# Optimization experiments

Hardware: AMD Instinct MI355X
Metric: run time of the kernel (lower is better)

The kernel has to match this reference:

```python
"""Hybrid decoder trunk: 4 layers of a parallel-branch (Griffin-style gated merge) residual block.

Each layer (sandwich RMSNorm around both sub-layers):
  u = RMSNorm_pre(h)
  one combined input projection of u -> [q | k | v | rnn_x | rnn_y | pool | gates]
  branch A: sliding-window (128) GQA with learned per-head sinks, partial rotary, banded blocks
  branch B: Griffin recurrent block: gelu(rnn_y) * RG-LRU(causal depthwise conv4(rnn_x))
  branch C: causal multi-scale pooling (windows 2/4/8/16 per channel group) minus token,
            per-group linear map, per-channel scale
  each branch projected to D_MODEL, merged by per-channel sigmoid gates from u, one output projection
  h = h + RMSNorm_post(mix)
  h = h + RMSNorm_post(SquaredReLU-MLP(RMSNorm_pre(h)))
Input x: (BATCH, SEQ, D_MODEL) float32.  Output: (BATCH, SEQ, D_MODEL).
"""
import jax, jax.numpy as jnp
from jax import lax
import numpy as np

D_MODEL = 1024
BATCH = 8
SEQ = 8192
DEPTH = 4

HEAD_DIM = 64
N_Q_HEADS = 16
N_KV_HEADS = 4
GROUP = N_Q_HEADS // N_KV_HEADS
WINDOW = 128
BLOCK = 128
ROT_DIM = HEAD_DIM // 4
ROPE_THETA = 500000.0
Q_WIDTH = N_Q_HEADS * HEAD_DIM
KV_WIDTH = N_KV_HEADS * HEAD_DIM
D_RNN = 1024
RNN_BLOCKS = 16
RNN_BW = D_RNN // RNN_BLOCKS
CONV_WIDTH = 4
LRU_C = 8.0
POOL_WINDOWS = (2, 4, 8, 16)
N_POOL_GROUPS = len(POOL_WINDOWS)
D_POOL = 1024
POOL_GW = D_POOL // N_POOL_GROUPS
N_BRANCHES = 3
D_FF = 4 * D_MODEL
EPS = 1e-6
NEG_INF = -1e30

D_IN = Q_WIDTH + 2 * KV_WIDTH + 2 * D_RNN + D_POOL + N_BRANCHES * D_MODEL
SPLITS = tuple(np.cumsum([Q_WIDTH, KV_WIDTH, KV_WIDTH, D_RNN, D_RNN, D_POOL]).tolist())


def rms_norm(x, g):
    xf = x.astype(jnp.float32)
    y = xf * lax.rsqrt(jnp.mean(xf * xf, axis=-1, keepdims=True) + EPS)
    return (y * g.astype(jnp.float32)).astype(x.dtype)


def rope_tables(seq):
    inv_freq = ROPE_THETA ** (-jnp.arange(0, ROT_DIM, 2, dtype=jnp.float32) / ROT_DIM)
    ang = jnp.arange(seq, dtype=jnp.float32)[:, None] * inv_freq[None, :]
    return jnp.cos(ang)[:, None, :], jnp.sin(ang)[:, None, :]


def apply_partial_rope(x, cos, sin):
    half = ROT_DIM // 2
    xf = x.astype(jnp.float32)
    x1, x2, rest = xf[..., :half], xf[..., half:ROT_DIM], xf[..., ROT_DIM:]
    out = jnp.concatenate([x1 * cos - x2 * sin, x2 * cos + x1 * sin, rest], axis=-1)
    return out.astype(x.dtype)


def sliding_window_attention(q, k, v, sinks):
    b, s = q.shape[0], q.shape[1]
    nb = s // BLOCK
    qb = q.reshape(b, nb, BLOCK, N_KV_HEADS, GROUP, HEAD_DIM)
    kb = k.reshape(b, nb, BLOCK, N_KV_HEADS, HEAD_DIM)
    vb = v.reshape(b, nb, BLOCK, N_KV_HEADS, HEAD_DIM)
    pad = ((0, 0), (1, 0), (0, 0), (0, 0), (0, 0))
    kcat = jnp.concatenate([jnp.pad(kb[:, :-1], pad), kb], axis=2)
    vcat = jnp.concatenate([jnp.pad(vb[:, :-1], pad), vb], axis=2)
    scores = jnp.einsum('bnqhgd,bnkhd->bnhgqk', qb, kcat).astype(jnp.float32) * (HEAD_DIM ** -0.5)
    qi = jnp.arange(BLOCK)[:, None]
    ki = jnp.arange(2 * BLOCK)[None, :]
    rel = qi + BLOCK - ki
    band = (rel >= 0) & (rel < WINDOW)
    has_prev = (jnp.arange(nb) > 0)[:, None, None]
    valid = band[None] & (has_prev | (ki >= BLOCK)[None])
    scores = jnp.where(valid[None, :, None, None], scores, NEG_INF)
    sink = sinks.astype(jnp.float32).reshape(N_KV_HEADS, GROUP)[None, None, :, :, None, None]
    m = jnp.maximum(jnp.max(scores, axis=-1, keepdims=True), sink)
    p = jnp.exp(scores - m)
    p = p / (jnp.sum(p, axis=-1, keepdims=True) + jnp.exp(sink - m))
    o = jnp.einsum('bnhgqk,bnkhd->bnqhgd', p.astype(v.dtype), vcat)
    return o.reshape(b, s, Q_WIDTH)


def causal_depthwise_conv(x, w, bias):
    s = x.shape[1]
    xp = jnp.pad(x, ((0, 0), (CONV_WIDTH - 1, 0), (0, 0)))
    y = bias
    for tap in range(CONV_WIDTH):
        y = y + xp[:, tap:tap + s] * w[tap]
    return y


def _lru_combine(e1, e2):
    a1, b1 = e1
    a2, b2 = e2
    return a1 * a2, a2 * b1 + b2


def rg_lru(x, w_a, b_a, w_i, b_i, lam):
    b, s, c = x.shape
    xf = x.astype(jnp.float32)
    xb = xf.reshape(b, s, RNN_BLOCKS, RNN_BW)
    r = jax.nn.sigmoid(jnp.einsum('bshi,hij->bshj', xb, w_a.astype(jnp.float32)).reshape(b, s, c) + b_a)
    i = jax.nn.sigmoid(jnp.einsum('bshi,hij->bshj', xb, w_i.astype(jnp.float32)).reshape(b, s, c) + b_i)
    log_a = LRU_C * r * jax.nn.log_sigmoid(lam.astype(jnp.float32))
    a = jnp.exp(log_a)
    u = jnp.sqrt(-jnp.expm1(2.0 * log_a)) * (i * xf)
    _, h = lax.associative_scan(_lru_combine, (a, u), axis=1)
    return h


def multi_scale_pool(p, w_groups, scale):
    b, s, c = p.shape
    pf = p.astype(jnp.float32)
    cs = jnp.cumsum(pf, axis=1)
    t = jnp.arange(s)
    outs = []
    for g, w in enumerate(POOL_WINDOWS):
        sl = slice(g * POOL_GW, (g + 1) * POOL_GW)
        c_g = cs[..., sl]
        lag = jnp.pad(c_g[:, :s - w], ((0, 0), (w, 0), (0, 0)))
        cnt = jnp.minimum(t + 1, w).astype(jnp.float32)[None, :, None]
        outs.append((c_g - lag) / cnt - pf[..., sl])
    pooled = jnp.stack(outs, axis=2)
    mixed = jnp.einsum('bsgi,gij->bsgj', pooled, w_groups.astype(jnp.float32)).reshape(b, s, c)
    return (mixed * scale.astype(jnp.float32)).astype(p.dtype)


def setup_inputs(seed: int = 0) -> dict:
    key = jax.random.key(seed)
    ks = jax.random.split(key, 24)
    f32 = jnp.float32

    def nrm(k, shape, fan_in):
        return jax.random.normal(k, shape, f32) * (fan_in ** -0.5)

    def gain(k, shape):
        return 1.0 + 0.05 * jax.random.normal(k, shape, f32)

    L = DEPTH
    a0 = jax.random.uniform(ks[11], (L, D_RNN), f32, 0.9, 0.999)
    return {
        "x": jax.random.normal(ks[0], (BATCH, SEQ, D_MODEL), f32),
        "norm_mix_pre": gain(ks[1], (L, D_MODEL)),
        "norm_mix_post": gain(ks[2], (L, D_MODEL)),
        "w_in": nrm(ks[3], (L, D_MODEL, D_IN), D_MODEL),
        "attn_sinks": 0.5 * jax.random.normal(ks[4], (L, N_Q_HEADS), f32),
        "w_attn_br": nrm(ks[5], (L, Q_WIDTH, D_MODEL), Q_WIDTH),
        "conv_w": nrm(ks[6], (L, CONV_WIDTH, D_RNN), CONV_WIDTH),
        "conv_b": 0.01 * jax.random.normal(ks[7], (L, D_RNN), f32),
        "w_rg_a": nrm(ks[8], (L, RNN_BLOCKS, RNN_BW, RNN_BW), RNN_BW),
        "b_rg_a": 0.01 * jax.random.normal(ks[9], (L, D_RNN), f32),
        "w_rg_i": nrm(ks[10], (L, RNN_BLOCKS, RNN_BW, RNN_BW), RNN_BW),
        "b_rg_i": 0.01 * jax.random.normal(ks[12], (L, D_RNN), f32),
        "lru_lambda": jnp.log(a0) - jnp.log1p(-a0),
        "w_rnn_br": nrm(ks[13], (L, D_RNN, D_MODEL), D_RNN),
        "w_pool_groups": nrm(ks[14], (L, N_POOL_GROUPS, POOL_GW, POOL_GW), POOL_GW),
        "pool_scale": gain(ks[15], (L, D_POOL)),
        "w_pool_br": nrm(ks[16], (L, D_POOL, D_MODEL), D_POOL),
        "w_out": nrm(ks[17], (L, D_MODEL, D_MODEL), D_MODEL),
        "norm_mlp_pre": gain(ks[18], (L, D_MODEL)),
        "norm_mlp_post": gain(ks[19], (L, D_MODEL)),
        "w_mlp_up": nrm(ks[20], (L, D_MODEL, D_FF), D_MODEL),
        "w_mlp_down": nrm(ks[21], (L, D_FF, D_MODEL), D_FF),
    }


def reference(x, norm_mix_pre, norm_mix_post, w_in, attn_sinks, w_attn_br, conv_w, conv_b,
              w_rg_a, b_rg_a, w_rg_i, b_rg_i, lru_lambda, w_rnn_br, w_pool_groups, pool_scale,
              w_pool_br, w_out, norm_mlp_pre, norm_mlp_post, w_mlp_up, w_mlp_down):
    b, s, _ = x.shape
    cos, sin = rope_tables(s)
    h = x
    for l in range(DEPTH):
        u = rms_norm(h, norm_mix_pre[l])
        proj = u @ w_in[l]
        q, k, v, xr, yr, pp, gt = jnp.split(proj, SPLITS, axis=-1)
        q = apply_partial_rope(q.reshape(b, s, N_Q_HEADS, HEAD_DIM), cos, sin)
        k = apply_partial_rope(k.reshape(b, s, N_KV_HEADS, HEAD_DIM), cos, sin)
        v = v.reshape(b, s, N_KV_HEADS, HEAD_DIM)
        attn_br = sliding_window_attention(q, k, v, attn_sinks[l]) @ w_attn_br[l]
        xc = causal_depthwise_conv(xr, conv_w[l], conv_b[l])
        hr = rg_lru(xc, w_rg_a[l], b_rg_a[l], w_rg_i[l], b_rg_i[l], lru_lambda[l])
        rnn_br = (hr * jax.nn.gelu(yr.astype(jnp.float32))).astype(h.dtype) @ w_rnn_br[l]
        pool_br = multi_scale_pool(pp, w_pool_groups[l], pool_scale[l]) @ w_pool_br[l]
        g = jax.nn.sigmoid(gt.astype(jnp.float32)).reshape(b, s, N_BRANCHES, D_MODEL)
        merged = (g[:, :, 0] * attn_br + g[:, :, 1] * rnn_br + g[:, :, 2] * pool_br).astype(h.dtype)
        mix = merged @ w_out[l]
        h = h + rms_norm(mix, norm_mix_post[l])
        m = rms_norm(h, norm_mlp_pre[l])
        y = jnp.square(jax.nn.relu(m @ w_mlp_up[l])) @ w_mlp_down[l]
        h = h + rms_norm(y, norm_mlp_post[l])
    return h
```

## Files before the change

### kernel.hip

```cpp
#include <hip/hip_runtime.h>
#include <hip/hip_cooperative_groups.h>
#include <cstdio>
#include <cstdint>
#include <cmath>
namespace cg = cooperative_groups;

#define LAS __attribute__((address_space(3)))
#define DI __device__ __forceinline__
typedef unsigned short bf16_t;
typedef short bf16x8 __attribute__((ext_vector_type(8)));
typedef short s16x4 __attribute__((ext_vector_type(4)));
typedef float f32x2 __attribute__((ext_vector_type(2)));
typedef float f32x4 __attribute__((ext_vector_type(4)));
typedef float f32x16 __attribute__((ext_vector_type(16)));
typedef unsigned u32x2 __attribute__((ext_vector_type(2)));
typedef unsigned u32x4 __attribute__((ext_vector_type(4)));
typedef __bf16 bf16x2_t __attribute__((ext_vector_type(2)));

constexpr int D = 1024, SEQ = 8192, BATCH = 8, DEPTH = 4, DIN = 7680, DFF = 4096;
constexpr int NCHUNK = 4, BPC = BATCH / NCHUNK, MC = BPC * SEQ;
constexpr int PC_Q = 0, PC_Y = 1024, PC_P = 2048, PC_K = 3072, PC_V = 3328, PC_X = 3584, PC_G = 4608;
constexpr size_t WO_IN = 0, WO_BR = WO_IN + (size_t)DIN * D, WO_OUT = WO_BR + 3ull * D * D, WO_PG = WO_OUT + (size_t)D * D, WO_UP = WO_PG + 4ull * 256 * 256,
                 WO_DN = WO_UP + (size_t)DFF * D, WO_RA = WO_DN + (size_t)DFF * D, WO_RI = WO_RA + 16ull * 64 * 64, WO_LAYER = WO_RI + 16ull * 64 * 64;
constexpr size_t MiB = 1ull << 20;
constexpr size_t WS_ROPE = 0, WS_W = 3 * MiB, WS_SUMS = 163 * MiB, WS_HB = 164 * MiB, WS_POOLED = 196 * MiB, WS_MERGED = 228 * MiB, WS_PROJ = 260 * MiB, HALF_STRIDE = 337 * MiB,
                 WS_CTL = 838 * MiB, WS_END = 839 * MiB;
constexpr size_t CTL_ZERO_BYTES = 65536;
static_assert(WO_LAYER * 2 * DEPTH <= 160 * MiB, "weights fit");
static_assert((size_t)MC * DIN * 2 == 240 * MiB && WS_PROJ + 240 * MiB <= WS_SUMS + HALF_STRIDE, "proj size");
constexpr size_t PROJ_MIX_OFF = 128 * MiB;
constexpr int LDS_BYTES = 147456;
constexpr float EPS = 1e-6f;
constexpr float LOG2E = 1.4426950408889634f;

DI unsigned pk2(float lo, float hi) { f32x2 v = {lo, hi}; bf16x2_t b = __builtin_convertvector(v, bf16x2_t); return __builtin_bit_cast(unsigned, b); }
DI float bflo(unsigned u) { return __uint_as_float(u << 16); }
DI float bfhi(unsigned u) { return __uint_as_float(u & 0xffff0000u); }
DI float bf1(bf16_t u) { return __uint_as_float(((unsigned)u) << 16); }
DI float wave_sum(float v) {
#pragma unroll
    for (int o = 1; o < 64; o <<= 1) v += __shfl_xor(v, o);
    return v;
}
DI float sigm(float x) { return __builtin_amdgcn_rcpf(1.0f + __builtin_amdgcn_exp2f(-x * LOG2E)); }
DI float gelu_tanh(float y) { const float z = 0.7978845608028654f * (y + 0.044715f * y * y * y); const float t = 1.0f - 2.0f * __builtin_amdgcn_rcpf(1.0f + __builtin_amdgcn_exp2f(2.0f * LOG2E * z)); return 0.5f * y * (1.0f + t); }
#define MFMA32(a, b, c) __builtin_amdgcn_mfma_f32_32x32x16_bf16((a), (b), (c), 0, 0, 0)

namespace pg8 {
constexpr int BM = 256, BK = 64, HALF = 128, HTB = HALF * BK * 2, STAGE_BYTES = 8 * HTB, NXCD = 8, WGM = 8;
__host__ __device__ __forceinline__ int lds_byte(int r, int c) { const int st = (r >> 4) * 2 + (c >> 5), rr = r & 15, cc = c & 31, ob = rr * 64 + cc * 2; return st * 1024 + (ob ^ (((ob >> 9) & 1) << 5)); }
__host__ __device__ __forceinline__ void stage_rc(int b, int& R, int& C) { const int st = b / 1024, sb = b % 1024, swz = sb ^ (((sb >> 9) & 1) << 5); R = (st >> 1) * 16 + swz / 64; C = (st & 1) * 32 + (swz % 64) / 2; }
__host__ __device__ __forceinline__ int perm32(int rho) { const int n = rho >> 4, i = rho & 15; return 8 * (i >> 2) + 4 * n + (i & 3); }

struct Unit { int pm, pn, z; };
enum { EP_BF16 = 0, EP_RELU2 = 1, EP_SCALE = 2, EP_MERGE = 4 };
struct Cfg { const bf16_t* A; const bf16_t* Bt; int lda, ldb, K, N, lz, zA, zB, pnA; };
DI Cfg gemm_cfg(int ph, unsigned char* ws, unsigned char* wg, int l) {
    const bf16_t* Wl = (const bf16_t*)(wg + WS_W) + (size_t)l * WO_LAYER; const bf16_t* proj = (const bf16_t*)(ws + WS_PROJ);
    Cfg c; c.zA = 0; c.zB = 0; c.pnA = 0; c.lda = D; c.ldb = D; c.K = D; c.N = D; c.lz = 4;
    if (ph == 0) { c.A = (const bf16_t*)(ws + WS_HB); c.Bt = Wl + WO_IN; c.N = DIN; }
    else if (ph == 2) { c.A = (const bf16_t*)(ws + WS_POOLED); c.pnA = 256; c.Bt = Wl + WO_PG; c.K = 256; c.ldb = 256; c.lz = 2; }
    else if (ph == 3) { c.A = proj + PC_Q; c.lda = DIN; c.zA = D; c.Bt = Wl + WO_BR; c.zB = D * D; c.K = 3 * D; }
    else if (ph == 4) { c.A = (const bf16_t*)(ws + WS_MERGED); c.Bt = Wl + WO_OUT; }
    else if (ph == 6) { c.A = (const bf16_t*)(ws + WS_HB); c.Bt = Wl + WO_UP; c.N = DFF; }
    else { c.A = proj; c.lda = DFF; c.Bt = Wl + WO_DN; c.K = DFF; c.ldb = DFF; c.lz = 6; }
    return c;
}
struct Sched {
    int nM, nN, nZ, nwg, G, c, nx;
    DI void init(int M, int N, int nZ_, int G_, int c_, int nx_) { nM = M / BM; nN = N / BM; nZ = nZ_; nwg = nM * nN; G = G_; c = c_; nx = nx_; }
    DI bool next(int i, Unit& u) const {
        const int t = i; u.z = 0;
        const long L = (long)t * G + c; if (L >= nwg) return false;
        int wgid = (int)L; { const int q = nwg / nx, r = nwg % nx, xcd = wgid % nx, off = wgid / nx; wgid = (xcd < r ? xcd * (q + 1) : r * (q + 1) + (xcd - r) * q) + off; }
        const int nig = WGM * nN, gid = wgid / nig, fm = gid * WGM, gsz = (nM - fm) < WGM ? (nM - fm) : WGM;
        u.pm = fm + ((wgid % nig) % gsz); u.pn = (wgid % nig) / gsz; return true;
    }
};

DI unsigned ror8(unsigned x) { return (unsigned)__builtin_amdgcn_mov_dpp((int)x, 0x128, 0xf, 0xf, true); }
DI void store_lines(bf16_t* Ob, size_t row, int ldc, int colw, int fr, int fq, const u32x4& w0, const u32x4& w1) {
    const bool lo = (fr & 8) == 0;
    const u32x4 snd = lo ? w1 : w0;
    u32x4 rcv; rcv.x = ror8(snd.x); rcv.y = ror8(snd.y); rcv.z = ror8(snd.z); rcv.w = ror8(snd.w);
    const u32x4 dA = lo ? w0 : rcv, dB = lo ? rcv : w1;
    const int col = colw + 8 * fq + (lo ? 0 : 32);
    __builtin_nontemporal_store(dA, (u32x4*)(Ob + (lo ? row : row - 8) * ldc + col));
    __builtin_nontemporal_store(dB, (u32x4*)(Ob + (lo ? row + 8 : row) * ldc + col));
}
DI void epilogue(const f32x4 (&acc)[2][2][4][2], int ph, unsigned char* ws, const float* pscale, const Unit& u, int wr, int wc, int fr, int fq) {
    const int row0 = u.pm * BM + wr * 64 + fr, colw = u.pn * BM + wc * 64, col0 = colw + 8 * fq;
    const int mode = (ph == 0 || ph == 4 || ph == 7) ? EP_BF16 : ph == 2 ? EP_SCALE : ph == 3 ? EP_MERGE : EP_RELU2;
    bf16_t* Ob = ph == 3 ? (bf16_t*)(ws + WS_MERGED) : (ph == 4 || ph == 7) ? (bf16_t*)(ws + WS_PROJ + PROJ_MIX_OFF) : (bf16_t*)(ws + WS_PROJ) + (ph == 2 ? PC_P : 0);
    const int ldc = (ph == 0 || ph == 2) ? DIN : (ph == 6 ? DFF : D);
    if (mode == EP_BF16 || mode == EP_RELU2) {
        const bool r2 = mode == EP_RELU2;
#pragma unroll
        for (int ai = 0; ai < 2; ++ai)
#pragma unroll
            for (int m = 0; m < 4; ++m) { u32x4 w[2];
#pragma unroll
                for (int bj = 0; bj < 2; ++bj) { f32x4 v0 = acc[ai][bj][m][0], v1 = acc[ai][bj][m][1];
                    if (r2) {
#pragma unroll
                        for (int j = 0; j < 4; ++j) { const float a = fmaxf(v0[j], 0.f), b = fmaxf(v1[j], 0.f); v0[j] = a * a; v1[j] = b * b; } }
                    w[bj].x = pk2(v0[0], v0[1]); w[bj].y = pk2(v0[2], v0[3]); w[bj].z = pk2(v1[0], v1[1]); w[bj].w = pk2(v1[2], v1[3]); }
                store_lines(Ob, (size_t)(row0 + ai * HALF + m * 16), ldc, colw, fr, fq, w[0], w[1]); }
    } else if (mode == EP_SCALE) {
        f32x4 sc[2][2];
#pragma unroll
        for (int bj = 0; bj < 2; ++bj)
#pragma unroll
            for (int n = 0; n < 2; ++n) sc[bj][n] = *(const f32x4*)(pscale + col0 + bj * 32 + 4 * n);
#pragma unroll
        for (int ai = 0; ai < 2; ++ai)
#pragma unroll
            for (int m = 0; m < 4; ++m) { u32x4 w[2];
#pragma unroll
                for (int bj = 0; bj < 2; ++bj) { const f32x4 v0 = acc[ai][bj][m][0] * sc[bj][0], v1 = acc[ai][bj][m][1] * sc[bj][1];
                    w[bj].x = pk2(v0[0], v0[1]); w[bj].y = pk2(v0[2], v0[3]); w[bj].z = pk2(v1[0], v1[1]); w[bj].w = pk2(v1[2], v1[3]); }
                store_lines(Ob, (size_t)(row0 + ai * HALF + m * 16), ldc, colw, fr, fq, w[0], w[1]); }
    } else {
        const bf16_t* gate = (const bf16_t*)(ws + WS_PROJ) + PC_G + 2 * D;
#pragma unroll
        for (int ai = 0; ai < 2; ++ai)
#pragma unroll
            for (int m = 0; m < 4; ++m) { const size_t row = (size_t)(row0 + ai * HALF + m * 16); u32x4 w[2];
#pragma unroll
                for (int bj = 0; bj < 2; ++bj) { const int col = col0 + bj * 32;
                    const u32x4 gw = *(const u32x4*)(gate + row * DIN + col);
                    const float ga[8] = {bflo(gw.x), bfhi(gw.x), bflo(gw.y), bfhi(gw.y), bflo(gw.z), bfhi(gw.z), bflo(gw.w), bfhi(gw.w)};
                    float f[8];
#pragma unroll
                    for (int j = 0; j < 8; ++j) f[j] = __builtin_amdgcn_rcpf(1.0f + __builtin_amdgcn_exp2f(-fmaxf(ga[j], -30.f) * LOG2E));
                    const f32x4 v0 = acc[ai][bj][m][0] * (f32x4){f[0], f[1], f[2], f[3]}, v1 = acc[ai][bj][m][1] * (f32x4){f[4], f[5], f[6], f[7]};
                    w[bj].x = pk2(v0[0], v0[1]); w[bj].y = pk2(v0[2], v0[3]); w[bj].z = pk2(v1[0], v1[1]); w[bj].w = pk2(v1[2], v1[3]); }
                store_lines(Ob, row, ldc, colw, fr, fq, w[0], w[1]);
                asm volatile("" ::: "memory"); }
    }
}
DI void merge_carry(f32x4 (&acc)[2][2][4][2], unsigned char* ws, const Unit& u, int z, int wr, int wc, int fr, int fq) {
    const int row0 = u.pm * BM + wr * 64 + fr, col0 = u.pn * BM + wc * 64 + 8 * fq;
    const bf16_t* gate = (const bf16_t*)(ws + WS_PROJ) + PC_G + (size_t)z * D;
#pragma unroll
    for (int ai = 0; ai < 2; ++ai)
#pragma unroll
        for (int m = 0; m < 4; ++m) { const size_t row = (size_t)(row0 + ai * HALF + m * 16);
#pragma unroll
            for (int bj = 0; bj < 2; ++bj) { const int col = col0 + bj * 32;
                const u32x4 gw = *(const u32x4*)(gate + row * DIN + col), hw = *(const u32x4*)(gate + row * DIN + D + col);
                const float ga[8] = {bflo(gw.x), bfhi(gw.x), bflo(gw.y), bfhi(gw.y), bflo(gw.z), bfhi(gw.z), bflo(gw.w), bfhi(gw.w)};
                const float gb[8] = {bflo(hw.x), bfhi(hw.x), bflo(hw.y), bfhi(hw.y), bflo(hw.z), bfhi(hw.z), bflo(hw.w), bfhi(hw.w)};
                float f[8];
#pragma unroll
                for (int j = 0; j < 8; ++j) { const float ea = __builtin_amdgcn_exp2f(-fmaxf(ga[j], -30.f) * LOG2E), eb = __builtin_amdgcn_exp2f(-fmaxf(gb[j], -30.f) * LOG2E);
                    f[j] = (1.0f + eb) * __builtin_amdgcn_rcpf(1.0f + ea); }
                acc[ai][bj][m][0] = acc[ai][bj][m][0] * (f32x4){f[0], f[1], f[2], f[3]}; acc[ai][bj][m][1] = acc[ai][bj][m][1] * (f32x4){f[4], f[5], f[6], f[7]};
                asm volatile("" ::: "memory"); } }
}

DI void gemm_phase(LAS unsigned char* lds, int ph, unsigned char* ws, unsigned char* wg, int l, const float* pscale, int G, int cidx, int nx) {
    int tid_ = threadIdx.x; asm volatile("" : "+v"(tid_));
    const int tid = tid_, wid = __builtin_amdgcn_readfirstlane(tid >> 6), lane = tid & 63, wr = wid >> 2, wc = wid & 3, fr = lane & 15, fq = lane >> 4;
    const Cfg g0 = gemm_cfg(ph, ws, wg, l);
    const int nt = g0.K / BK, lda = g0.lda, ldb = g0.ldb, lz = g0.lz, ntzm = (1 << g0.lz) - 1;
    const size_t zAb = (size_t)g0.zA * 2, zBb = (size_t)g0.zB * 2;
    Sched S; S.init(MC, g0.N, 1, G, cidx, nx);
    unsigned voffA[2], voffB[2];
#pragma unroll
    for (int i = 0; i < 2; ++i) { int R, C; stage_rc(tid * 16 + i * 8192, R, C); const int Rb = (R >> 5) * 64 + perm32(R & 31);
        voffA[i] = (unsigned)(R * lda + C) * 2u; voffB[i] = (unsigned)(Rb * ldb + C) * 2u; }
    const size_t kstep = (size_t)(BK * 2);
    const size_t hstepA = (size_t)HALF * lda * 2, hstepB = (size_t)32 * ldb * 2;
    const unsigned ldsw = (unsigned)wid * 1024u;
    const int aoff = lds_byte(wr * 64 + fr, fq * 8), boff = lds_byte(wc * 32 + fr, fq * 8);
#define PG8_SA(b, h) (((b) * 2 + (h)) * HTB)
#define PG8_SB(b, h) ((4 + (b) * 2 + (h)) * HTB)
#define PG8_STAGE(bufoff, gbase, voff) do { _Pragma("unroll") for (int _i = 0; _i < 2; ++_i) \
        __builtin_amdgcn_global_load_lds((const unsigned*)((const char*)(gbase) + (voff)[_i]), (LAS unsigned*)(lds + (bufoff) + ldsw + _i * 8192), 16, 0, 0); } while (0)
// ... 130 lines not shown
    if (do_rope) for (int i = gw * 64 + lane; i < SEQ * 8; i += NGW * 64) {
        const int pos = i >> 3, j = i & 7;
        const float ang = (float)pos * p.inv_freq[j];
        const double a = (double)ang * 0.15915494309189535; const double n = __builtin_rint(a); const float fr = (float)(a - n);
        rope[pos * 16 + j] = __builtin_amdgcn_cosf(fr); rope[pos * 16 + 8 + j] = __builtin_amdgcn_sinf(fr);
    }
}

DI void rowpass(const float* hsrc, const bf16_t* mix, const float* gpost, const float* gnext, float* hdst, bf16_t* hb, int gw, int NGW, int lane) {
    for (int m0 = gw * 2; m0 < MC; m0 += NGW * 2) {
        f32x4 hv[2][4], mv[2][4];
#pragma unroll
        for (int r = 0; r < 2; ++r)
#pragma unroll
            for (int j = 0; j < 4; ++j) hv[r][j] = __builtin_nontemporal_load((const f32x4*)(hsrc + (size_t)(m0 + r) * D + 256 * j + 4 * lane));
        if (mix) {
#pragma unroll
            for (int r = 0; r < 2; ++r)
#pragma unroll
                for (int j = 0; j < 4; ++j) { const u32x2 w = __builtin_nontemporal_load((const u32x2*)(mix + (size_t)(m0 + r) * D + 256 * j + 4 * lane)); mv[r][j] = (f32x4){bflo(w.x), bfhi(w.x), bflo(w.y), bfhi(w.y)}; }
            float ss[2] = {0.f, 0.f};
#pragma unroll
            for (int r = 0; r < 2; ++r)
#pragma unroll
                for (int j = 0; j < 4; ++j) ss[r] += (mv[r][j].x * mv[r][j].x + mv[r][j].y * mv[r][j].y) + (mv[r][j].z * mv[r][j].z + mv[r][j].w * mv[r][j].w);
#pragma unroll
            for (int o = 1; o < 64; o <<= 1) { ss[0] += __shfl_xor(ss[0], o); ss[1] += __shfl_xor(ss[1], o); }
#pragma unroll
            for (int r = 0; r < 2; ++r) { const float rs = 1.0f / sqrtf(ss[r] * (1.0f / D) + EPS);
#pragma unroll
                for (int j = 0; j < 4; ++j) { const f32x4 gp = *(const f32x4*)(gpost + 256 * j + 4 * lane); hv[r][j] += mv[r][j] * rs * gp; *(f32x4*)(hdst + (size_t)(m0 + r) * D + 256 * j + 4 * lane) = hv[r][j]; } }
        }
        if (gnext) {
            float ss[2] = {0.f, 0.f};
#pragma unroll
            for (int r = 0; r < 2; ++r)
#pragma unroll
                for (int j = 0; j < 4; ++j) ss[r] += (hv[r][j].x * hv[r][j].x + hv[r][j].y * hv[r][j].y) + (hv[r][j].z * hv[r][j].z + hv[r][j].w * hv[r][j].w);
#pragma unroll
            for (int o = 1; o < 64; o <<= 1) { ss[0] += __shfl_xor(ss[0], o); ss[1] += __shfl_xor(ss[1], o); }
#pragma unroll
            for (int r = 0; r < 2; ++r) { const float rs = 1.0f / sqrtf(ss[r] * (1.0f / D) + EPS);
#pragma unroll
                for (int j = 0; j < 4; ++j) { const f32x4 gn = *(const f32x4*)(gnext + 256 * j + 4 * lane); const f32x4 o = hv[r][j] * rs * gn;
                    u32x2 w; w.x = pk2(o.x, o.y); w.y = pk2(o.z, o.w); *(u32x2*)(hb + (size_t)(m0 + r) * D + 256 * j + 4 * lane) = w; } }
        }
    }
}

DI void rope8(u32x4& v, const u32x4& pr, const float* tab, bool second) {
    const f32x4 c0 = *(const f32x4*)tab, c1 = *(const f32x4*)(tab + 4), s0 = *(const f32x4*)(tab + 8), s1 = *(const f32x4*)(tab + 12);
    const float sg = second ? 1.f : -1.f;
    float x[8] = {bflo(v.x), bfhi(v.x), bflo(v.y), bfhi(v.y), bflo(v.z), bfhi(v.z), bflo(v.w), bfhi(v.w)};
    const float y[8] = {bflo(pr.x), bfhi(pr.x), bflo(pr.y), bfhi(pr.y), bflo(pr.z), bfhi(pr.z), bflo(pr.w), bfhi(pr.w)};
    const float cs[8] = {c0.x, c0.y, c0.z, c0.w, c1.x, c1.y, c1.z, c1.w}, sn[8] = {s0.x, s0.y, s0.z, s0.w, s1.x, s1.y, s1.z, s1.w};
#pragma unroll
    for (int j = 0; j < 8; ++j) x[j] = x[j] * cs[j] + sg * y[j] * sn[j];
    v.x = pk2(x[0], x[1]); v.y = pk2(x[2], x[3]); v.z = pk2(x[4], x[5]); v.w = pk2(x[6], x[7]);
}
constexpr int KS_LD = 72, VT_LD = 260, ATT_VT_OFF = 256 * KS_LD * 2;
DI void attn_unit(LAS unsigned char* lds, bf16_t* P, const float* rope, const float* sinks, int unit, int tid, int wid, int lane) {
    const int kvh = unit & 3, n = (unit >> 2) & 63, b = unit >> 8;
    const long rowblk = (long)b * SEQ + n * 128;
    LAS bf16_t* Ks = (LAS bf16_t*)lds; LAS bf16_t* Vt = (LAS bf16_t*)(lds + ATT_VT_OFF);
#pragma unroll
    for (int i = 0; i < 4; ++i) {
        const int pc = tid + 512 * i, key = pc >> 3, dg = pc & 7;
        const bool valid = (n > 0) || key >= 128;
        u32x4 kv = {0u, 0u, 0u, 0u}, vv = {0u, 0u, 0u, 0u};
        if (valid) { const bf16_t* src = P + (size_t)(rowblk - 128 + key) * DIN + kvh * 64 + dg * 8; kv = *(const u32x4*)(src + PC_K); vv = *(const u32x4*)(src + PC_V); }
        u32x4 pr; pr.x = __shfl_xor(kv.x, 1); pr.y = __shfl_xor(kv.y, 1); pr.z = __shfl_xor(kv.z, 1); pr.w = __shfl_xor(kv.w, 1);
        if (dg < 2) { const int pos = valid ? (n * 128 - 128 + key) : 0; rope8(kv, pr, rope + pos * 16, dg == 1); }
        *(LAS u32x4*)(Ks + key * KS_LD + dg * 8) = kv;
        const unsigned vw[4] = {vv.x, vv.y, vv.z, vv.w};
#pragma unroll
        for (int j = 0; j < 4; ++j) { Vt[(dg * 8 + 2 * j) * VT_LD + key] = (bf16_t)(vw[j] & 0xffffu); Vt[(dg * 8 + 2 * j + 1) * VT_LD + key] = (bf16_t)(vw[j] >> 16); }
    }
    __syncthreads();
    const int g = wid >> 1, head = kvh * 4 + g, q = lane & 31, hl = lane >> 5;
    const float sinkv = sinks[head] * LOG2E;
    const float cscale = 0.125f * LOG2E;
#pragma unroll 1
    for (int sb = 0; sb < 2; ++sb) {
        const int r0 = 64 * (wid & 1) + 32 * sb;
        bf16_t* qrow = P + (size_t)(rowblk + r0 + q) * DIN + PC_Q + head * 64;
        u32x4 qf[4];
#pragma unroll
        for (int s = 0; s < 4; ++s) qf[s] = *(const u32x4*)(qrow + 16 * s + 8 * hl);
        { u32x4 pr; pr.x = __shfl_xor(qf[0].x, 32); pr.y = __shfl_xor(qf[0].y, 32); pr.z = __shfl_xor(qf[0].z, 32); pr.w = __shfl_xor(qf[0].w, 32);
          rope8(qf[0], pr, rope + (n * 128 + r0 + q) * 16, hl == 1); }
        f32x16 S[5];
#pragma unroll
        for (int kt = 0; kt < 5; ++kt) {
#pragma unroll
            for (int i = 0; i < 16; ++i) S[kt][i] = 0.f;
#pragma unroll
            for (int s = 0; s < 4; ++s) { const bf16x8 kf = *(const LAS bf16x8*)(Ks + (r0 + 32 * kt + q) * KS_LD + 16 * s + 8 * hl);
                S[kt] = MFMA32(kf, __builtin_bit_cast(bf16x8, qf[s]), S[kt]); }
        }
#pragma unroll
        for (int i = 0; i < 16; ++i) { const int kl = 8 * (i >> 2) + 4 * hl + (i & 3);
            if (kl <= q) S[0][i] = -1e30f;
            if (kl > q) S[4][i] = -1e30f; }
        if (n == 0) {
#pragma unroll
            for (int kt = 0; kt < 4; ++kt) if (r0 + 32 * kt < 128) {
#pragma unroll
                for (int i = 0; i < 16; ++i) S[kt][i] = -1e30f; }
        }
        float mx = -1e30f;
#pragma unroll
        for (int kt = 0; kt < 5; ++kt)
#pragma unroll
            for (int i = 0; i < 16; ++i) mx = fmaxf(mx, S[kt][i]);
        mx = fmaxf(mx, __shfl_xor(mx, 32));
        const float M2 = fmaxf(mx * cscale, sinkv);
        float l = 0.f;
#pragma unroll
        for (int kt = 0; kt < 5; ++kt)
#pragma unroll
            for (int i = 0; i < 16; ++i) { const float pv = __builtin_amdgcn_exp2f(S[kt][i] * cscale - M2); l += pv; S[kt][i] = pv; }
        l += __shfl_xor(l, 32);
        l += __builtin_amdgcn_exp2f(sinkv - M2);
        const float inv = __builtin_amdgcn_rcpf(l);
        f32x16 O[2];
#pragma unroll
        for (int i = 0; i < 16; ++i) { O[0][i] = 0.f; O[1][i] = 0.f; }
#pragma unroll
        for (int kt = 0; kt < 5; ++kt)
#pragma unroll
            for (int s2 = 0; s2 < 2; ++s2) {
                u32x4 pw; pw.x = pk2(S[kt][8 * s2 + 0], S[kt][8 * s2 + 1]); pw.y = pk2(S[kt][8 * s2 + 2], S[kt][8 * s2 + 3]); pw.z = pk2(S[kt][8 * s2 + 4], S[kt][8 * s2 + 5]); pw.w = pk2(S[kt][8 * s2 + 6], S[kt][8 * s2 + 7]);
                const bf16x8 pf = __builtin_bit_cast(bf16x8, pw);
#pragma unroll
                for (int dt = 0; dt < 2; ++dt) {
                    const LAS bf16_t* vp = Vt + (32 * dt + q) * VT_LD + r0 + 32 * kt + 16 * s2 + 4 * hl;
                    const u32x2 v0 = *(const LAS u32x2*)vp, v1 = *(const LAS u32x2*)(vp + 8);
                    u32x4 vw; vw.x = v0.x; vw.y = v0.y; vw.z = v1.x; vw.w = v1.y;
                    O[dt] = MFMA32(__builtin_bit_cast(bf16x8, vw), pf, O[dt]);
                }
            }
        bf16_t* orow = qrow;
#pragma unroll
        for (int dt = 0; dt < 2; ++dt)
#pragma unroll
            for (int a = 0; a < 4; ++a) { u32x2 w; w.x = pk2(O[dt][4 * a] * inv, O[dt][4 * a + 1] * inv); w.y = pk2(O[dt][4 * a + 2] * inv, O[dt][4 * a + 3] * inv);
                *(u32x2*)(orow + 32 * dt + 8 * a + 4 * hl) = w; }
    }
    __syncthreads();
}

constexpr int NCH = SEQ / 128;
DI void rnn_phase(LAS unsigned char* lds, bf16_t* P, const bf16_t* WaT, const bf16_t* WiT, const float* convw, const float* convb, const float* ba, const float* bi, const float* lam,
                  f32x2* sums, bool fin, int bx, int G, int tid, int wid, int lane) {
    constexpr int NU = BPC * NCH * 16;
    LAS float* XC = (LAS float*)lds; LAS float* AA = (LAS float*)(lds + 32768); LAS bf16_t* XB = (LAS bf16_t*)(lds + 65536); LAS bf16_t* WL = (LAS bf16_t*)(lds + 83968);
    LAS float* SG = (LAS float*)(lds + 102400); LAS float* PF = (LAS float*)(lds + 106496); LAS float* CW = (LAS float*)(lds + 110592);
    const int t = tid >> 2, cq = tid & 3;
    const int tt = wid >> 1, nt = wid & 1, l32 = lane & 31, hl = lane >> 5;
    int cur_hbk = -1; float bac = 0.f, bic = 0.f, k8c = 0.f;
    u32x4 xr[4][2];
#define RNN_LOAD_XR(uu) do { const int hb_ = (uu) & 15, c_ = ((uu) >> 4) & 63, b_ = (uu) >> 10; const size_t rb_ = (size_t)b_ * SEQ + c_ * 128; \
        _Pragma("unroll") for (int tap = 0; tap < 4; ++tap) { const int tp_ = c_ * 128 + t + tap - 3; \
            if (tp_ >= 0) { const bf16_t* src_ = P + (rb_ + t + tap - 3) * DIN + PC_X + hb_ * 64 + 16 * cq; xr[tap][0] = *(const u32x4*)src_; xr[tap][1] = *(const u32x4*)(src_ + 8); } \
            else { xr[tap][0] = (u32x4){0u, 0u, 0u, 0u}; xr[tap][1] = (u32x4){0u, 0u, 0u, 0u}; } } } while (0)
    int u = bx; if (u >= NU) return;
    RNN_LOAD_XR(u);
    for (; u < NU; u += G) {
        const int hbk = u & 15, c = (u >> 4) & 63, b = u >> 10;
        const size_t rowbase = (size_t)b * SEQ + c * 128; const int ch0 = hbk * 64;
        if (hbk != cur_hbk) {
            const int nn = tid >> 3, k8 = tid & 7;
            *(LAS u32x4*)(WL + nn * 72 + 8 * k8) = *(const u32x4*)(WaT + (size_t)hbk * 4096 + nn * 64 + 8 * k8);
            *(LAS u32x4*)(WL + 64 * 72 + nn * 72 + 8 * k8) = *(const u32x4*)(WiT + (size_t)hbk * 4096 + nn * 64 + 8 * k8);
            if (tid < 320) CW[tid] = tid < 256 ? convw[(tid >> 6) * D + ch0 + (tid & 63)] : convb[ch0 + tid - 256];
            const int chg = ch0 + 32 * nt + l32;
            bac = ba[chg]; bic = bi[chg]; k8c = -8.0f * LOG2E * log1pf(expf(-lam[chg]));
            cur_hbk = hbk;
            __syncthreads();
        }
        unsigned short yv[16]; float Ap = 1.f, Hp = 0.f;
        bf16_t* yp = P + (rowbase + 16 * wid) * DIN + PC_Y + ch0 + lane;
        if (fin) {
#pragma unroll
            for (int j = 0; j < 16; ++j) yv[j] = yp[(size_t)j * DIN];
#pragma unroll
            for (int k = 0; k < 8; ++k) { const int j = 8 * wid + k; if (j < c) { const f32x2 sv = sums[((size_t)b * NCH + j) * D + ch0 + lane]; Hp = sv.x * Hp + sv.y; Ap *= sv.x; } }
        }
        {
            f32x4 acc[4];
#pragma unroll
            for (int j = 0; j < 4; ++j) acc[j] = *(const LAS f32x4*)(CW + 256 + 16 * cq + 4 * j);
#pragma unroll
            for (int tap = 0; tap < 4; ++tap) {
                const u32x4 x0 = xr[tap][0], x1 = xr[tap][1];
                const LAS float* wp = CW + tap * 64 + 16 * cq;
                const f32x4 w0 = *(const LAS f32x4*)wp, w1 = *(const LAS f32x4*)(wp + 4), w2 = *(const LAS f32x4*)(wp + 8), w3 = *(const LAS f32x4*)(wp + 12);
                acc[0] += (f32x4){bflo(x0.x), bfhi(x0.x), bflo(x0.y), bfhi(x0.y)} * w0; acc[1] += (f32x4){bflo(x0.z), bfhi(x0.z), bflo(x0.w), bfhi(x0.w)} * w1;
                acc[2] += (f32x4){bflo(x1.x), bfhi(x1.x), bflo(x1.y), bfhi(x1.y)} * w2; acc[3] += (f32x4){bflo(x1.z), bfhi(x1.z), bflo(x1.w), bfhi(x1.w)} * w3;
            }
#pragma unroll
            for (int j = 0; j < 4; ++j) *(LAS f32x4*)(XC + t * 64 + 16 * cq + 4 * j) = acc[j];
            u32x4 o0, o1; o0.x = pk2(acc[0].x, acc[0].y); o0.y = pk2(acc[0].z, acc[0].w); o0.z = pk2(acc[1].x, acc[1].y); o0.w = pk2(acc[1].z, acc[1].w);
            o1.x = pk2(acc[2].x, acc[2].y); o1.y = pk2(acc[2].z, acc[2].w); o1.z = pk2(acc[3].x, acc[3].y); o1.w = pk2(acc[3].z, acc[3].w);
            *(LAS u32x4*)(XB + t * 72 + 16 * cq) = o0; *(LAS u32x4*)(XB + t * 72 + 16 * cq + 8) = o1;
        }
        if (u + G < NU) RNN_LOAD_XR(u + G);
        if (fin) { PF[wid * 64 + lane] = Ap; PF[512 + wid * 64 + lane] = Hp; }
        __syncthreads();
        {
            f32x16 aR, aI;
#pragma unroll
            for (int i = 0; i < 16; ++i) { aR[i] = 0.f; aI[i] = 0.f; }
#pragma unroll
            for (int s = 0; s < 4; ++s) {
                const bf16x8 af = *(const LAS bf16x8*)(XB + (32 * tt + l32) * 72 + 16 * s + 8 * hl);
                const bf16x8 bR = *(const LAS bf16x8*)(WL + (32 * nt + l32) * 72 + 16 * s + 8 * hl);
                const bf16x8 bI = *(const LAS bf16x8*)(WL + 64 * 72 + (32 * nt + l32) * 72 + 16 * s + 8 * hl);
                aR = MFMA32(af, bR, aR); aI = MFMA32(af, bI, aI);
            }
            const int ch = 32 * nt + l32;
#pragma unroll
            for (int i = 0; i < 16; ++i) { const int tok = 32 * tt + 8 * (i >> 2) + 4 * hl + (i & 3);
                const float r = sigm(aR[i] + bac), ig = sigm(aI[i] + bic);
                const float a = __builtin_amdgcn_exp2f(k8c * r);
                const float mult = __builtin_amdgcn_sqrtf(fmaxf(1.0f - a * a, 0.f));
                const float xv = XC[tok * 64 + ch];
                AA[tok * 64 + ch] = a; XC[tok * 64 + ch] = mult * ig * xv; }
        }
        __syncthreads();
        {
            const int ch = lane, seg = wid;
            float A = 1.f, H = 0.f;
#pragma unroll
            for (int j = 0; j < 16; ++j) { const int tk = 16 * seg + j; const float a = AA[tk * 64 + ch], uu = XC[tk * 64 + ch]; H = a * H + uu; A *= a; }
            SG[seg * 64 + ch] = A; SG[512 + seg * 64 + ch] = H;
            __syncthreads();
            if (!fin) {
                if (wid == 0) { float Ac = 1.f, Hc = 0.f;
#pragma unroll
                    for (int s = 0; s < 8; ++s) { const float sa = SG[s * 64 + ch]; Hc = sa * Hc + SG[512 + s * 64 + ch]; Ac *= sa; }
                    sums[((size_t)b * NCH + c) * D + ch0 + ch] = (f32x2){Ac, Hc}; }
            } else {
                float h = 0.f;
#pragma unroll
                for (int w = 0; w < 8; ++w) h = PF[w * 64 + ch] * h + PF[512 + w * 64 + ch];
                for (int s = 0; s < seg; ++s) h = SG[s * 64 + ch] * h + SG[512 + s * 64 + ch];
#pragma unroll
                for (int j = 0; j < 16; ++j) { const int tk = 16 * seg + j; const float a = AA[tk * 64 + ch], uu = XC[tk * 64 + ch]; h = a * h + uu;
                    const float o = h * gelu_tanh(bf1(yv[j]));
                    yp[(size_t)j * DIN] = (bf16_t)(pk2(o, 0.f) & 0xffffu); }
            }
        }
        __syncthreads();
    }
#undef RNN_LOAD_XR
}

DI void pool_item(const bf16_t* P, bf16_t* pooled, int idx) {
    const int cg8 = idx & 127, run = idx >> 7; const size_t row0 = (size_t)run * 8; const int t0 = (int)(row0 & (SEQ - 1));
    const int ch = cg8 * 8, w = 2 << (ch >> 8);
    const bf16_t* src = P + PC_P + ch;
    float sum[8];
#pragma unroll
    for (int j = 0; j < 8; ++j) sum[j] = 0.f;
    for (int k = 1; k < w; ++k) if (t0 - k >= 0) { const u32x4 x = *(const u32x4*)(src + (row0 - k) * DIN);
        sum[0] += bflo(x.x); sum[1] += bfhi(x.x); sum[2] += bflo(x.y); sum[3] += bfhi(x.y); sum[4] += bflo(x.z); sum[5] += bfhi(x.z); sum[6] += bflo(x.w); sum[7] += bfhi(x.w); }
#pragma unroll
    for (int j = 0; j < 8; ++j) {
        const int t = t0 + j; const u32x4 x = *(const u32x4*)(src + (row0 + j) * DIN);
        const float cur[8] = {bflo(x.x), bfhi(x.x), bflo(x.y), bfhi(x.y), bflo(x.z), bfhi(x.z), bflo(x.w), bfhi(x.w)};
#pragma unroll
        for (int e = 0; e < 8; ++e) sum[e] += cur[e];
        const float ic = __builtin_amdgcn_rcpf((float)(t + 1 < w ? t + 1 : w));
        u32x4 o; o.x = pk2(sum[0] * ic - cur[0], sum[1] * ic - cur[1]); o.y = pk2(sum[2] * ic - cur[2], sum[3] * ic - cur[3]);
        o.z = pk2(sum[4] * ic - cur[4], sum[5] * ic - cur[5]); o.w = pk2(sum[6] * ic - cur[6], sum[7] * ic - cur[7]);
        *(u32x4*)(pooled + (row0 + j) * D + ch) = o;
        if (t - w + 1 >= 0) { const u32x4 y = *(const u32x4*)(src + (row0 + j - w + 1) * DIN);
            sum[0] -= bflo(y.x); sum[1] -= bfhi(y.x); sum[2] -= bflo(y.y); sum[3] -= bfhi(y.y); sum[4] -= bflo(y.z); sum[5] -= bfhi(y.z); sum[6] -= bflo(y.w); sum[7] -= bfhi(y.w); }
    }
}


#define XB_TMO      128
#define XB_XCNT(j)  (256  + 64 * (j))
#define XB_XSUB(j)  (1280 + 64 * (j))
#define XB_XGEN(j)  (2304 + 64 * (j))
#define XB_TOP      3328
#define XB_TOPGEN   3392
#define XCD_BAR_WORDS 3456
#define XB_SPIN_CAP (1u << 22)
DI unsigned xb_ld(unsigned* p)              { return __hip_atomic_load(p, __ATOMIC_RELAXED, __HIP_MEMORY_SCOPE_AGENT); }
DI unsigned xb_add(unsigned* p, unsigned v) { return __hip_atomic_fetch_add(p, v, __ATOMIC_RELAXED, __HIP_MEMORY_SCOPE_AGENT); }
DI unsigned xb_xcc_id() { return (unsigned)__builtin_amdgcn_s_getreg((3 << 11) | 20) & 0xFu; }
#define XB_SPIN(cond, bar) do { unsigned _sp = 0; while (cond) { __builtin_amdgcn_s_sleep(1); \
    if ((++_sp & 255u) == 0u) { if (xb_ld(&(bar)[XB_TMO])) break; if (_sp > XB_SPIN_CAP) { atomicAdd(&(bar)[XB_TMO], 1u); break; } } } } while (0)
struct XcdBarrier { unsigned* bar; unsigned x; volatile LAS unsigned* st; unsigned n; };
DI XcdBarrier xcd_barrier_post(unsigned* bar, volatile LAS unsigned* st, unsigned n) {
    XcdBarrier b; b.bar = bar; b.x = xb_xcc_id(); b.st = st; b.n = n;
    if (threadIdx.x == 0) (void)xb_add(&bar[XB_XCNT(b.x)], 1u);
    return b;
}
DI void xcd_barrier_complete(unsigned* bar, unsigned x, unsigned G, unsigned& nloc, unsigned& nx) {
    unsigned sum, cnt, mine, sp = 0u;
    for (;;) {
        sum = 0u; cnt = 0u; mine = 0u;
#pragma unroll
        for (unsigned j = 0; j < 16; ++j) { const unsigned c = xb_ld(&bar[XB_XCNT(j)]); sum += c; cnt += (c > 0u) ? 1u : 0u; mine = (j == x) ? c : mine; }
        if (sum == G) break;
        __builtin_amdgcn_s_sleep(1);
        if ((++sp & 255u) == 0u) { if (xb_ld(&bar[XB_TMO])) break; if (sp > XB_SPIN_CAP) { atomicAdd(&bar[XB_TMO], 1u); break; } }
    }
    nloc = mine > 0u ? mine : 1u; nx = cnt > 0u ? cnt : 1u;
}
DI void xcd_barrier(const XcdBarrier& b) {
    asm volatile("s_waitcnt vmcnt(0)" ::: "memory");
    __syncthreads();
    if (threadIdx.x == 0) {
        unsigned* bar = b.bar;
        __builtin_amdgcn_s_waitcnt(0);
        unsigned nloc = b.st[0], nx = b.st[1];
        if (nloc == 0u) { xcd_barrier_complete(bar, b.x, b.n, nloc, nx); b.st[0] = nloc; b.st[1] = nx; }
        const unsigned old = xb_add(&bar[XB_XSUB(b.x)], 1u);
        const unsigned gen = old / nloc;
        if (old + 1u == (gen + 1u) * nloc) {
            __builtin_amdgcn_fence(__ATOMIC_RELEASE, "agent");
            asm volatile("s_waitcnt vmcnt(0)" ::: "memory");
            const unsigned og = xb_add(&bar[XB_TOP], 1u);
            const unsigned tg = og / nx;
            if (og + 1u == (tg + 1u) * nx) xb_add(&bar[XB_TOPGEN], 1u);
            else XB_SPIN(xb_ld(&bar[XB_TOPGEN]) == tg, bar);
            __builtin_amdgcn_fence(__ATOMIC_ACQUIRE, "agent");
            xb_add(&bar[XB_XGEN(b.x)], 1u);
            asm volatile("s_waitcnt vmcnt(0)" ::: "memory");
        } else {
            XB_SPIN(xb_ld(&bar[XB_XGEN(b.x)]) == gen, bar);
            __builtin_amdgcn_fence(__ATOMIC_ACQUIRE, "agent");
            asm volatile("s_waitcnt vmcnt(0)" ::: "memory");
        }
    }
    __syncthreads();
}

__global__ void __launch_bounds__(512, 2) mega_fwd(Params p) {
    extern __shared__ __attribute__((aligned(16))) unsigned char lds_raw[];
    LAS unsigned char* lds = (LAS unsigned char*)lds_raw;
    cg::grid_group grid = cg::this_grid();
    const int Gfull = gridDim.x, bfull = blockIdx.x;
    const int half = (bfull & 7) >> 2, bx = (bfull >> 3) * 4 + (bfull & 3), G = Gfull >> 1, NGW = G * 8;
#define TID_LOCAL() int tid_ = threadIdx.x; asm volatile("" : "+v"(tid_)); const int tid = tid_, lane = tid & 63, wid = __builtin_amdgcn_readfirstlane(tid >> 6), gw = bx * 8 + wid; (void)lane; (void)gw; (void)tid
    volatile LAS unsigned* xst = (volatile LAS unsigned*)(lds + 131072 + 512);
    if (threadIdx.x < 2) xst[threadIdx.x] = 0u;
    __syncthreads();
    unsigned* ctl = (unsigned*)(p.ws + WS_CTL);
    XcdBarrier xbar = xcd_barrier_post(ctl + half * 4096, xst, (unsigned)G);
    unsigned* wflag = ctl + 8192 + 64;
    { TID_LOCAL(); const int gwf = bfull * 8 + wid; prologue(p, lds, 0, 1, true, gwf, Gfull * 8, wid, lane); }
    grid.sync();
    if (half == 1) {
        TID_LOCAL(); prologue(p, lds, 1, DEPTH, false, gw, NGW, wid, lane);
        asm volatile("s_waitcnt vmcnt(0)" ::: "memory"); __syncthreads();
        if (tid == 0) { __builtin_amdgcn_fence(__ATOMIC_RELEASE, "agent"); asm volatile("s_waitcnt vmcnt(0)" ::: "memory"); __hip_atomic_fetch_add(wflag, 1u, __ATOMIC_RELAXED, __HIP_MEMORY_SCOPE_AGENT); }
    }
    bool first = true, wready = (half == 1);
#define STEP_SYNC() do { if (!first) xcd_barrier(xbar); first = false; } while (0)
    for (int cj = 0; cj < NCHUNK / 2; ++cj) {
        const int ck = half * (NCHUNK / 2) + cj;
        { STEP_SYNC(); TID_LOCAL(); int ckx = ck; unsigned char* ws = p.ws + (size_t)half * HALF_STRIDE; asm volatile("" : "+s"(ckx), "+s"(ws));
            rowpass(p.in[I_X] + (size_t)ckx * MC * D, nullptr, nullptr, p.in[I_NMIXPRE], p.out + (size_t)ckx * MC * D, (bf16_t*)(ws + WS_HB), gw, NGW, lane); }
        for (int l = 0; l < DEPTH; ++l) {
            if (!wready && l >= 1) {
                if (threadIdx.x == 0) { unsigned sp = 0; while (__hip_atomic_load(wflag, __ATOMIC_RELAXED, __HIP_MEMORY_SCOPE_AGENT) < (unsigned)G) { __builtin_amdgcn_s_sleep(2); if (++sp > (1u << 24)) break; }
                    __builtin_amdgcn_fence(__ATOMIC_ACQUIRE, "agent"); asm volatile("s_waitcnt vmcnt(0)" ::: "memory"); }
                __syncthreads(); wready = true;
            }
            for (int ph = 0; ph < 9; ++ph) {
                STEP_SYNC();
                if (ph == 1) {
                    TID_LOCAL(); int lx = l; unsigned char* ws = p.ws + (size_t)half * HALF_STRIDE; unsigned char* wg = p.ws; asm volatile("" : "+s"(lx), "+s"(ws), "+s"(wg));
                    bf16_t* proj = (bf16_t*)(ws + WS_PROJ);
                    for (int u = bx; u < BPC * 64 * 4; u += G) attn_unit(lds, proj, (const float*)(wg + WS_ROPE), p.in[I_SINKS] + lx * 16, u, tid, wid, lane);
                    for (int idx = bx * 512 + tid; idx < (MC / 8) * 128; idx += G * 512) pool_item(proj, (bf16_t*)(ws + WS_POOLED), idx);
                }
                if (ph == 1 || ph == 2) {
                    TID_LOCAL(); int lx = l; unsigned char* ws = p.ws + (size_t)half * HALF_STRIDE; unsigned char* wg = p.ws; asm volatile("" : "+s"(lx), "+s"(ws), "+s"(wg));
                    const bf16_t* Wl = (const bf16_t*)(wg + WS_W) + (size_t)lx * WO_LAYER;
                    rnn_phase(lds, (bf16_t*)(ws + WS_PROJ), Wl + WO_RA, Wl + WO_RI, p.in[I_CONVW] + (size_t)lx * 4 * D, p.in[I_CONVB] + lx * D, p.in[I_BRGA] + lx * D, p.in[I_BRGI] + lx * D, p.in[I_LAM] + lx * D,
                              (f32x2*)(ws + WS_SUMS), ph == 2, bx, G, tid, wid, lane);
                }
                if (ph == 5 || ph == 8) {
                    TID_LOCAL(); int lx = l, ckx = ck; unsigned char* ws = p.ws + (size_t)half * HALF_STRIDE; asm volatile("" : "+s"(lx), "+s"(ckx), "+s"(ws));
                    const float* gpost = (ph == 5 ? p.in[I_NMIXPOST] : p.in[I_NMLPPOST]) + lx * D;
                    const float* gnext = ph == 5 ? p.in[I_NMLPPRE] + lx * D : (lx + 1 < DEPTH ? p.in[I_NMIXPRE] + (lx + 1) * D : nullptr);
                    float* hck = p.out + (size_t)ckx * MC * D;
                    rowpass(lx == 0 && ph == 5 ? p.in[I_X] + (size_t)ckx * MC * D : hck, (const bf16_t*)(ws + WS_PROJ + PROJ_MIX_OFF), gpost, gnext, hck, (bf16_t*)(ws + WS_HB), gw, NGW, lane);
                }
                if (ph == 0 || ph == 2 || ph == 3 || ph == 4 || ph == 6 || ph == 7) {
                    int lx = l; unsigned char* ws = p.ws + (size_t)half * HALF_STRIDE; unsigned char* wg = p.ws; asm volatile("" : "+s"(lx), "+s"(ws), "+s"(wg));
                    pg8::gemm_phase(lds, ph, ws, wg, lx, p.in[I_PSCALE] + lx * D, G, bx, (Gfull & 7) == 0 ? 4 : 1);
                }
            }
        }
    }
}

#ifndef MK_MULTI
#define MK_MULTI 0
#endif
extern "C" void kernel_launch(void* const* d_in, const int* in_sizes, int n_in, void* d_out, int out_size, void* d_ws, size_t ws_size, hipStream_t stream) {
    static int grid = 0;
    if (grid == 0) {
        if (n_in != 22 || ws_size < WS_END) { fprintf(stderr, "kernel_launch: unexpected n_in %d / ws_size %zu (need %zu)\n", n_in, ws_size, (size_t)WS_END); grid = -1; return; }
        int dev = 0, cus = 0, per_cu = 0;
        hipGetDevice(&dev); hipDeviceGetAttribute(&cus, hipDeviceAttributeMultiprocessorCount, dev);
        if (hipFuncSetAttribute((const void*)mega_fwd, hipFuncAttributeMaxDynamicSharedMemorySize, LDS_BYTES) != hipSuccess) { fprintf(stderr, "kernel_launch: hipFuncSetAttribute failed\n"); grid = -1; return; }
        if (hipOccupancyMaxActiveBlocksPerMultiprocessor(&per_cu, (const void*)mega_fwd, 512, LDS_BYTES) != hipSuccess || per_cu < 1) { fprintf(stderr, "kernel_launch: occupancy query gave %d\n", per_cu); per_cu = 1; }
        (void)hipGetLastError();
        grid = (cus * per_cu) & ~7;
        fprintf(stderr, "kernel_launch: grid %d (cus %d x %d)\n", grid, cus, per_cu);
    }
    if (grid < 0) return;
    if (hipMemsetAsync((char*)d_ws + WS_CTL, 0, CTL_ZERO_BYTES, stream) != hipSuccess) { fprintf(stderr, "kernel_launch: memset failed\n"); return; }
    Params p{};
    for (int i = 0; i < 22; ++i) p.in[i] = (const float*)d_in[i];
    p.out = (float*)d_out; p.ws = (unsigned char*)d_ws;
    for (int j = 0; j < 8; ++j) p.inv_freq[j] = (float)pow(500000.0, -(double)j / 8.0);
    p.lo = 0; p.hi = 0; void* args[] = {&p};
    hipError_t e = hipLaunchCooperativeKernel((const void*)mega_fwd, dim3(grid), dim3(512), args, LDS_BYTES, stream);
    if (e != hipSuccess) fprintf(stderr, "cooperative launch failed: %s (grid %d)\n", hipGetErrorString(e), grid);
}
```

Measured before the change: 14.13 ms.

## Cache RG-LRU gate and input values in fp16 to skip recompute in final pass

New measurement: 13.95 ms (median of 2 runs). No clear change (-1.3%).

```diff
diff --git a/kernel.hip b/kernel.hip
--- a/kernel.hip
+++ b/kernel.hip
@@ -24,7 +24,7 @@
                  WO_DN = WO_UP + (size_t)DFF * D, WO_RA = WO_DN + (size_t)DFF * D, WO_RI = WO_RA + 16ull * 64 * 64, WO_LAYER = WO_RI + 16ull * 64 * 64;
 constexpr size_t MiB = 1ull << 20;
 constexpr size_t WS_ROPE = 0, WS_W = 3 * MiB, WS_SUMS = 163 * MiB, WS_HB = 164 * MiB, WS_POOLED = 196 * MiB, WS_MERGED = 228 * MiB, WS_PROJ = 260 * MiB, HALF_STRIDE = 337 * MiB,
-                 WS_CTL = 838 * MiB, WS_END = 839 * MiB;
+                 WS_CTL = 838 * MiB, WS_AU = 840 * MiB  , WS_END = 968 * MiB;
 constexpr size_t CTL_ZERO_BYTES = 65536;
 static_assert(WO_LAYER * 2 * DEPTH <= 160 * MiB, "weights fit");
 static_assert((size_t)MC * DIN * 2 == 240 * MiB && WS_PROJ + 240 * MiB <= WS_SUMS + HALF_STRIDE, "proj size");
@@ -461,8 +461,9 @@
 
 constexpr int NCH = SEQ / 128;
 DI void rnn_phase(LAS unsigned char* lds, bf16_t* P, const bf16_t* WaT, const bf16_t* WiT, const float* convw, const float* convb, const float* ba, const float* bi, const float* lam,
-                  f32x2* sums, bool fin, int bx, int G, int tid, int wid, int lane) {
+                  f32x2* sums, unsigned* au, bool fin, int bx, int G, int tid, int wid, int lane) {
     constexpr int NU = BPC * NCH * 16;
+    typedef _Float16 h2_t __attribute__((ext_vector_type(2)));
     LAS float* XC = (LAS float*)lds; LAS float* AA = (LAS float*)(lds + 32768); LAS bf16_t* XB = (LAS bf16_t*)(lds + 65536); LAS bf16_t* WL = (LAS bf16_t*)(lds + 83968);
     LAS float* SG = (LAS float*)(lds + 102400); LAS float* PF = (LAS float*)(lds + 106496); LAS float* CW = (LAS float*)(lds + 110592);
     const int t = tid >> 2, cq = tid & 3;
@@ -473,6 +474,33 @@
         _Pragma("unroll") for (int tap = 0; tap < 4; ++tap) { const int tp_ = c_ * 128 + t + tap - 3; \
             if (tp_ >= 0) { const bf16_t* src_ = P + (rb_ + t + tap - 3) * DIN + PC_X + hb_ * 64 + 16 * cq; xr[tap][0] = *(const u32x4*)src_; xr[tap][1] = *(const u32x4*)(src_ + 8); } \
             else { xr[tap][0] = (u32x4){0u, 0u, 0u, 0u}; xr[tap][1] = (u32x4){0u, 0u, 0u, 0u}; } } } while (0)
+    if (fin) {
+        for (int u2 = bx; u2 < NU; u2 += G) {
+            const int hbk = u2 & 15, c = (u2 >> 4) & 63, b = u2 >> 10;
+            const size_t rowbase = (size_t)b * SEQ + c * 128; const int ch0 = hbk * 64, ch = lane, seg = wid;
+            const unsigned* aup = au + (rowbase + 16 * seg) * D + ch0 + ch;
+            bf16_t* yp = P + (rowbase + 16 * seg) * DIN + PC_Y + ch0 + ch;
+            unsigned w[16]; unsigned short yv[16];
+#pragma unroll
+            for (int j = 0; j < 16; ++j) { w[j] = aup[(size_t)j * D]; yv[j] = yp[(size_t)j * DIN]; }
+            float Ap = 1.f, Hp = 0.f;
+#pragma unroll
+            for (int k = 0; k < 8; ++k) { const int j = 8 * wid + k; if (j < c) { const f32x2 sv = sums[((size_t)b * NCH + j) * D + ch0 + lane]; Hp = sv.x * Hp + sv.y; Ap *= sv.x; } }
+            float av[16], uv[16]; float A = 1.f, H = 0.f;
+#pragma unroll
+            for (int j = 0; j < 16; ++j) { const h2_t v = __builtin_bit_cast(h2_t, w[j]); av[j] = 1.0f - (float)v.x; uv[j] = (float)v.y; H = av[j] * H + uv[j]; A *= av[j]; }
+            SG[seg * 64 + ch] = A; SG[512 + seg * 64 + ch] = H; PF[wid * 64 + lane] = Ap; PF[512 + wid * 64 + lane] = Hp;
+            __syncthreads();
+            float h = 0.f;
+#pragma unroll
+            for (int q8 = 0; q8 < 8; ++q8) h = PF[q8 * 64 + ch] * h + PF[512 + q8 * 64 + ch];
+            for (int s2 = 0; s2 < seg; ++s2) h = SG[s2 * 64 + ch] * h + SG[512 + s2 * 64 + ch];
+#pragma unroll
+            for (int j = 0; j < 16; ++j) { h = av[j] * h + uv[j]; const float o = h * gelu_tanh(bf1(yv[j])); yp[(size_t)j * DIN] = (bf16_t)(pk2(o, 0.f) & 0xffffu); }
+            __syncthreads();
+        }
+        return;
+    }
     int u = bx; if (u >= NU) return;
     RNN_LOAD_XR(u);
     for (; u < NU; u += G) {
@@ -535,7 +563,8 @@
                 const float a = __builtin_amdgcn_exp2f(k8c * r);
                 const float mult = __builtin_amdgcn_sqrtf(fmaxf(1.0f - a * a, 0.f));
                 const float xv = XC[tok * 64 + ch];
-                AA[tok * 64 + ch] = a; XC[tok * 64 + ch] = mult * ig * xv; }
+                const float uu_ = mult * ig * xv; AA[tok * 64 + ch] = a; XC[tok * 64 + ch] = uu_;
+                { const h2_t pv = {(_Float16)(1.0f - a), (_Float16)uu_}; au[(rowbase + tok) * D + ch0 + ch] = __builtin_bit_cast(unsigned, pv); } }
         }
         __syncthreads();
         {
@@ -695,7 +724,7 @@
                     TID_LOCAL(); int lx = l; unsigned char* ws = p.ws + (size_t)half * HALF_STRIDE; unsigned char* wg = p.ws; asm volatile("" : "+s"(lx), "+s"(ws), "+s"(wg));
                     const bf16_t* Wl = (const bf16_t*)(wg + WS_W) + (size_t)lx * WO_LAYER;
                     rnn_phase(lds, (bf16_t*)(ws + WS_PROJ), Wl + WO_RA, Wl + WO_RI, p.in[I_CONVW] + (size_t)lx * 4 * D, p.in[I_CONVB] + lx * D, p.in[I_BRGA] + lx * D, p.in[I_BRGI] + lx * D, p.in[I_LAM] + lx * D,
-                              (f32x2*)(ws + WS_SUMS), ph == 2, bx, G, tid, wid, lane);
+                              (f32x2*)(ws + WS_SUMS), (unsigned*)(wg + WS_AU + (size_t)half * 64 * MiB), ph == 2, bx, G, tid, wid, lane);
                 }
                 if (ph == 5 || ph == 8) {
                     TID_LOCAL(); int lx = l, ckx = ck; unsigned char* ws = p.ws + (size_t)half * HALF_STRIDE; asm volatile("" : "+s"(lx), "+s"(ckx), "+s"(ws));
```
